# Kernel tuning notes

Measured on AMD Instinct MI355X. Metric: run time of the kernel, lower is better.

Reference implementation:

```python
import math
import jax, jax.numpy as jnp
from jax import lax
import numpy as np

D_MODEL = 1024
BATCH = 4
SEQ = 8192
DEPTH = 1
DEC_BATCH = 32
DEC_SEQ = 4
PAST_LEN = 16384

DN_HEADS = 4
DN_DK = 128
DN_DV = 128
CONV_W = 4
DN_CHUNK = 64
DN_QK = DN_HEADS * DN_DK
DN_V = DN_HEADS * DN_DV
CONV_DIM = 2 * DN_QK + DN_V
SW_GROUPS = ((128, 1), (512, 4), (2048, 16))
SW_HEADS = 4
SW_DH = 64
SW_W = SW_HEADS * SW_DH
SW_BLOCK = 128
IN_SIZES = (DN_QK, DN_QK, DN_V, DN_HEADS, DN_HEADS, DN_V) + (SW_W,) * (3 * len(SW_GROUPS))
IN_DIM = sum(IN_SIZES)
MIX_OUT = DN_V + SW_W
MEM_LEN = 256
MEM_HEADS = 4
MEM_DH = D_MODEL // MEM_HEADS
PEER_HEADS = 8
PEER_NKEYS = 128
PEER_N = PEER_NKEYS * PEER_NKEYS
PEER_DQ = 256
PEER_DHALF = PEER_DQ // 2
PEER_TOPK = 16
PEER_BLOCK = 128
NORM_EPS = 1e-6


F32 = jnp.float32


def rmsnorm(x, g):
    xf = x.astype(F32)
    y = xf * lax.rsqrt(jnp.mean(xf * xf, axis=-1, keepdims=True) + NORM_EPS)
    return (y * g.astype(F32)).astype(x.dtype)


def l2norm(x):
    xf = x.astype(F32)
    return xf * lax.rsqrt(jnp.sum(xf * xf, axis=-1, keepdims=True) + NORM_EPS)


def short_conv(x, buf, w):
    t = x.shape[1]
    xp = jnp.concatenate([buf.astype(x.dtype), x], axis=1)
    y = xp[:, 0:t] * w[0]
    for j in range(1, CONV_W):
        y = y + xp[:, j:j + t] * w[j]
    return jax.nn.silu(y), xp[:, t:]


def gated_delta_rule(q, k, v, g, beta, s0):
    bn, t, nh, dk = q.shape
    dv = v.shape[-1]
    c = DN_CHUNK
    pad = (-t) % c
    nc = (t + pad) // c

    def prep(a):
        a = jnp.pad(a, [(0, 0), (0, pad)] + [(0, 0)] * (a.ndim - 2))
        a = a.reshape((bn, nc, c) + a.shape[2:])
        return jnp.moveaxis(a, 3, 2)

    q, k, v, g, beta = prep(q), prep(k), prep(v), prep(g), prep(beta)
    gc = jnp.cumsum(g, axis=-1)
    idx = jnp.arange(c)
    causal = idx[:, None] >= idx[None, :]
    strict = idx[:, None] > idx[None, :]
    gam = jnp.exp(jnp.where(causal, gc[..., :, None] - gc[..., None, :], -jnp.inf))
    kb = k * beta[..., None]
    lmat = jnp.where(strict, jnp.einsum('bnhik,bnhjk->bnhij', kb, k) * gam, 0.0)
    eye = jnp.broadcast_to(jnp.eye(c, dtype=F32), lmat.shape)
    rhs = jnp.concatenate([v * beta[..., None], kb * jnp.exp(gc)[..., None]], axis=-1)
    sol = lax.linalg.triangular_solve(eye + lmat, rhs, left_side=True, lower=True, unit_diagonal=True)
    u0, wk = sol[..., :dv], sol[..., dv:]
    aqk = jnp.where(causal, jnp.einsum('bnhik,bnhjk->bnhij', q, k) * gam, 0.0)
    qg = q * jnp.exp(gc)[..., None]
    kd = k * jnp.exp(gc[..., -1:] - gc)[..., None]
    dlast = jnp.exp(gc[..., -1])

    def step(s, xs):
        u0_c, w_c, aqk_c, qg_c, kd_c, dl_c = xs
        u = u0_c - jnp.einsum('bhck,bhkv->bhcv', w_c, s)
        o = jnp.einsum('bhck,bhkv->bhcv', qg_c, s) + jnp.einsum('bhij,bhjv->bhiv', aqk_c, u)
        s = s * dl_c[..., None, None] + jnp.einsum('bhck,bhcv->bhkv', kd_c, u)
        return s, o

    xs = (jnp.moveaxis(u0, 1, 0), jnp.moveaxis(wk, 1, 0), jnp.moveaxis(aqk, 1, 0),
          jnp.moveaxis(qg, 1, 0), jnp.moveaxis(kd, 1, 0), jnp.moveaxis(dlast, 1, 0))
    s_fin, o = lax.scan(step, s0, xs)
    o = jnp.moveaxis(o, 0, 1)
    o = jnp.moveaxis(o, 2, 3).reshape(bn, nc * c, nh, dv)[:, :t]
    return o, s_fin


def deltanet_group(qa, ka, va, ag, bg, z, conv_buf, s0, conv_w, a_log, dt_bias, g_onorm):
    bn, t, _ = qa.shape
    act, conv_new = short_conv(jnp.concatenate([qa, ka, va], axis=-1), conv_buf, conv_w)
    q, k, v = jnp.split(act, [DN_QK, 2 * DN_QK], axis=-1)
    q = l2norm(q.reshape(bn, t, DN_HEADS, DN_DK)) * (DN_DK ** -0.5)
    k = l2norm(k.reshape(bn, t, DN_HEADS, DN_DK))
    v = v.reshape(bn, t, DN_HEADS, DN_DV).astype(F32)
    beta = jax.nn.sigmoid(bg.astype(F32))
    g = -jnp.exp(a_log.astype(F32)) * jax.nn.softplus(ag.astype(F32) + dt_bias.astype(F32))
    o, s_new = gated_delta_rule(q, k, v, g, beta, s0.astype(F32))
    o = rmsnorm(o, g_onorm) * jax.nn.silu(z.reshape(bn, t, DN_HEADS, DN_DV).astype(F32))
    return o.reshape(bn, t, DN_V).astype(qa.dtype), conv_new, s_new.astype(qa.dtype)


def dilated_prompt(q, k, v, window, dil):
    bn, t, nh, dh = q.shape
    ln = t // dil
    nb = -(-ln // SW_BLOCK)
    lp = nb * SW_BLOCK
    span = window // dil

    def sub(a):
        a = a.reshape(bn, ln, dil, nh, dh).transpose(0, 2, 1, 3, 4)
        a = jnp.pad(a, ((0, 0), (0, 0), (0, lp - ln), (0, 0), (0, 0)))
        return a.reshape(bn, dil, nb, SW_BLOCK, nh, dh)

    def band(a):
        prev = jnp.pad(a, ((0, 0), (0, 0), (1, 0), (0, 0), (0, 0), (0, 0)))[:, :, :-1]
        return jnp.concatenate([prev, a], axis=3)

    qs = sub(q)
    kk, vv = band(sub(k)), band(sub(v))
    s = jnp.einsum('brnqhc,brnkhc->brnhqk', qs, kk, preferred_element_type=F32) * (dh ** -0.5)
    qi = jnp.arange(SW_BLOCK)[:, None]
    ki = jnp.arange(2 * SW_BLOCK)[None, :]
    dist = SW_BLOCK + qi - ki
    kpos = (jnp.arange(nb)[:, None, None] - 1) * SW_BLOCK + ki[None]
    mask = (dist >= 0) & (dist <= span) & (kpos >= 0)
    s = jnp.where(mask[None, None, :, None], s, -jnp.inf)
    lse = jax.nn.logsumexp(s, axis=-1)
    p = jnp.exp(s - lse[..., None])
    o = jnp.einsum('brnhqk,brnkhc->brnqhc', p, vv.astype(F32))
    o = o.reshape(bn, dil, lp, nh, dh)[:, :, :ln].transpose(0, 2, 1, 3, 4).reshape(bn, t, nh, dh)
    lse = lse.transpose(0, 1, 2, 4, 3).reshape(bn, dil, lp, nh)[:, :, :ln]
    lse = lse.transpose(0, 2, 1, 3).reshape(bn, t, nh)
    return o, lse


def dilated_sample(q, k, v, buf, window, dil):
    bn, tn, nh, dh = q.shape
    wb = buf.shape[1]
    kc = jnp.concatenate([buf[:, :, 0].astype(k.dtype), k], axis=1)
    vc = jnp.concatenate([buf[:, :, 1].astype(v.dtype), v], axis=1)
    m = jnp.arange(window // dil + 1)
    j = wb + jnp.arange(tn)[:, None] - m[None, :] * dil
    valid = j >= 0
    jc = jnp.clip(j, 0)
    kg = kc[:, jc]
    vg = vc[:, jc]
    s = jnp.einsum('bthc,btmhc->bhtm', q, kg, preferred_element_type=F32) * (dh ** -0.5)
    s = jnp.where(valid[None, None], s, -jnp.inf)
    lse = jax.nn.logsumexp(s, axis=-1)
    p = jnp.exp(s - lse[..., None])
    o = jnp.einsum('bhtm,btmhc->bthc', p, vg.astype(F32))
    new_buf = jnp.stack([kc, vc], axis=2)[:, -min(window, wb + tn):]
    return o, lse.transpose(0, 2, 1), new_buf


def token_mixer(a, conv_buf, s0, wins, w_in, conv_w, a_log, dt_bias, g_onorm, w_out):
    bn, t, _ = a.shape
    proj = a @ w_in
    parts = jnp.split(proj, [int(o) for o in np.cumsum(IN_SIZES)[:-1]], axis=-1)
    qa, ka, va, ag, bg, z = parts[:6]
    sw = parts[6:]
    if conv_buf is None:
        conv_buf = jnp.zeros((bn, CONV_W - 1, CONV_DIM), a.dtype)
    if s0 is None:
        s0 = jnp.zeros((bn, DN_HEADS, DN_DK, DN_DV), F32)
    o_dn, conv_new, s_new = deltanet_group(qa, ka, va, ag, bg, z, conv_buf, s0,
                                           conv_w, a_log, dt_bias, g_onorm)
    outs, lses, wins_new = [], [], []
    for gi, (win, dil) in enumerate(SW_GROUPS):
        q, k, v = [p.reshape(bn, t, SW_HEADS, SW_DH) for p in sw[3 * gi:3 * gi + 3]]
        if wins is None:
            o, l = dilated_prompt(q, k, v, win, dil)
            nbuf = jnp.stack([k, v], axis=2)[:, -min(win, t):]
        else:
            o, l, nbuf = dilated_sample(q, k, v, wins[gi], win, dil)
        outs.append(o)
        lses.append(l)
        wins_new.append(nbuf)
    wgt = jax.nn.softmax(jnp.stack(lses, axis=0), axis=0)
    o_sw = jnp.sum(wgt[..., None] * jnp.stack(outs, axis=0), axis=0).reshape(bn, t, SW_W)
    y = jnp.concatenate([o_dn, o_sw.astype(a.dtype)], axis=-1) @ w_out
    return y, conv_new, s_new, wins_new


def memory_kv(mem, g_memkv, w_mkv):
    bn = mem.shape[0]
    return (rmsnorm(mem, g_memkv) @ w_mkv).reshape(bn, MEM_LEN, 2, MEM_HEADS, MEM_DH)


def mem_attend(c, kv, w_mq, w_mo):
    bn, t, _ = c.shape
    q = (c @ w_mq).reshape(bn, t, MEM_HEADS, MEM_DH)
    s = jnp.einsum('bthc,bmhc->bhtm', q, kv[:, :, 0], preferred_element_type=F32) * (MEM_DH ** -0.5)
    p = jax.nn.softmax(s, axis=-1)
    o = jnp.einsum('bhtm,bmhc->bthc', p, kv[:, :, 1].astype(F32))
    return o.reshape(bn, t, MEM_HEADS * MEM_DH).astype(c.dtype) @ w_mo


def peer(f, w_pq, sub_keys, expert_u, expert_v):
    bn, t, d = f.shape
    n = bn * t
    pad = (-n) % PEER_BLOCK
    flat = jnp.pad(f.reshape(n, d), ((0, pad), (0, 0))).reshape(-1, PEER_BLOCK, d)

    def block(xb):
        q = (xb @ w_pq).reshape(PEER_BLOCK, PEER_HEADS, 2, PEER_DHALF)
        s = jnp.einsum('thpc,hpnc->thpn', q, sub_keys, preferred_element_type=F32)
        sv, si = lax.top_k(s, PEER_TOPK)
        cand = sv[:, :, 0, :, None] + sv[:, :, 1, None, :]
        cv, ci = lax.top_k(cand.reshape(PEER_BLOCK, PEER_HEADS, PEER_TOPK * PEER_TOPK), PEER_TOPK)
        i1 = jnp.take_along_axis(si[:, :, 0], ci // PEER_TOPK, axis=-1)
        i2 = jnp.take_along_axis(si[:, :, 1], ci % PEER_TOPK, axis=-1)
        eid = i1 * PEER_NKEYS + i2
        gate = jax.nn.softmax(cv, axis=-1)
        hid = jax.nn.gelu(jnp.einsum('thkd,td->thk', expert_u[eid], xb, preferred_element_type=F32))
        out = jnp.einsum('thk,thkd->td', gate * hid, expert_v[eid].astype(F32))
        return out.astype(f.dtype)

    out = lax.map(block, flat)
    return out.reshape(-1, d)[:n].reshape(bn, t, d)


def layer(h, conv_buf, s0, wins, kv, g_mix, w_in, conv_w, a_log, dt_bias, g_onorm, w_out,
          g_memq, w_mq, w_mo, g_ffn, w_pq, sub_keys, expert_u, expert_v):
    mix, conv_new, s_new, wins_new = token_mixer(rmsnorm(h, g_mix), conv_buf, s0, wins, w_in,
                                                 conv_w, a_log, dt_bias, g_onorm, w_out)
    h = h + mix
    h = h + mem_attend(rmsnorm(h, g_memq), kv, w_mq, w_mo)
    h = h + peer(rmsnorm(h, g_ffn), w_pq, sub_keys, expert_u, expert_v)
    return h, conv_new, s_new, wins_new


def setup_inputs(seed: int = 0) -> dict:
    key = jax.random.key(seed)
    ks = iter(jax.random.split(key, 40))

    def nrm(shape, scale):
        return jax.random.normal(next(ks), shape, F32) * scale

    def gain(shape):
# ... rest of the reference not shown
```

## Files before the change

### kernel.hip

```cpp
#include <hip/hip_runtime.h>
#include <hip/hip_cooperative_groups.h>
#include <cstdio>
namespace cg = cooperative_groups;

typedef unsigned short u16;
typedef __attribute__((ext_vector_type(8))) short bf16x8;
typedef __attribute__((ext_vector_type(4))) float f32x4;
typedef __attribute__((ext_vector_type(2))) __bf16 bf2_t;

#define DI __device__ __forceinline__
#define MFMA(a, b, c) __builtin_amdgcn_mfma_f32_16x16x32_bf16((a), (b), (c), 0, 0, 0)

constexpr int MP = 32768, MS = 128, MT = 32896;
constexpr int NP = 4352;
constexpr int SEQ = 8192;
constexpr float EPS = 1e-6f;
constexpr size_t DN_ITEM = 73728;

constexpr size_t O_YP = 0, O_YS = 33554432, O_PDELTA = 33685504, O_PCONV = 33947648, O_PW1 = 33966080,
                 O_PW2 = 34228224, O_PW3 = 35276800, O_PMEM = 39471104, O_SDELTA = 41568256, O_SCONV = 43665408,
                 O_SW1 = 43812864, O_SW2 = 45910016, O_SW3 = 54298624;

struct Params {
  const float *x_prompt, *x_sample, *state_delta, *state_conv, *cw1, *cw2, *cw3, *cache_mem, *mem_prompt;
  const float *g_mix, *w_in, *conv_w, *a_log, *dt_bias, *g_onorm, *w_out, *g_memq, *g_memkv, *w_mq, *w_mkv, *w_mo;
  const float *g_ffn, *w_pq, *sub_keys, *expert_u, *expert_v, *g_final;
  float* out;
  u16 *WtIn, *WtOut, *WtMq, *WtMkv, *WtMo, *WtPq, *subkb, *Amem;
  unsigned char* E8;
  float* rs;
  float *gb, *ssq1, *ssq2, *dl;
  u16 *Kb, *VTf;
  u16* proj;
  float *h1, *h2;
  u16* pq;
  char* dnops;
  u16 *A0, *A1, *qb, *attn, *A2;
  int* eid;
  float* gate;
  u16 *vT, *osw, *odn, *Amix;
  float* lse;
};

#define AS1 __attribute__((address_space(1)))
template <typename T> DI T* G(T* q) { return q; }
typedef const bf16x8 AS1* gb8p;
typedef const u16 AS1* gu16p;
typedef __attribute__((ext_vector_type(4))) unsigned u32x4;
DI u16 f2bf(float x) { unsigned u = __float_as_uint(x); u += 0x7fffu + ((u >> 16) & 1u); return (u16)(u >> 16); }
DI float bf2f(u16 h) { return __uint_as_float(((unsigned)h) << 16); }
DI unsigned pack2(float a, float b) { return (unsigned)f2bf(a) | ((unsigned)f2bf(b) << 16); }
DI float bflo(unsigned d) { return __uint_as_float(d << 16); }
DI float bfhi(unsigned d) { return __uint_as_float(d & 0xffff0000u); }
DI bf16x8 pack8(f32x4 a, f32x4 b) {
  uint4 r; r.x = pack2(a[0], a[1]); r.y = pack2(a[2], a[3]); r.z = pack2(b[0], b[1]); r.w = pack2(b[2], b[3]);
  return __builtin_bit_cast(bf16x8, r);
}
DI float wave_sum(float v) {
#pragma unroll
  for (int o = 32; o > 0; o >>= 1) v += __shfl_xor(v, o);
  return v;
}
DI float wave_max(float v) {
#pragma unroll
  for (int o = 32; o > 0; o >>= 1) v = fmaxf(v, __shfl_xor(v, o));
  return v;
}
DI float siluf(float x) { return x / (1.f + __expf(-x)); }
DI float geluf(float x) { return 0.5f * x * (1.f + tanhf(0.7978845608028654f * (x + 0.044715f * x * x * x))); }
DI int permk(int kg, int j) { return (j < 4) ? (kg * 4 + j) : (16 + kg * 4 + (j - 4)); }
DI void cvt8(const float* __restrict__ s, u16* __restrict__ d) {
  float4 a = *(const float4*)s, b = *(const float4*)(s + 4);
  uint4 r; r.x = pack2(a.x, a.y); r.y = pack2(a.z, a.w); r.z = pack2(b.x, b.y); r.w = pack2(b.z, b.w);
  *(uint4*)d = r;
}
DI unsigned ordf(float f) { unsigned u = __float_as_uint(f); return (u & 0x80000000u) ? ~u : (u | 0x80000000u); }
DI float unordf(unsigned k) { unsigned u = (k & 0x80000000u) ? (k & 0x7fffffffu) : ~k; return __uint_as_float(u); }
DI unsigned umax(unsigned a, unsigned b) { return a > b ? a : b; }
template <typename T> DI T sel4(int L, T a, T b, T c, T d) { return L == 0 ? a : (L == 1 ? b : (L == 2 ? c : d)); }

#define AS3 __attribute__((address_space(3)))
template <int MODE, int K>
DI void gemm_tile(const Params& p, const u16* __restrict__ A, int lda, const u16* __restrict__ Bt, int tm, int tn,
                          char* smem) {
  const int tid = threadIdx.x, lane = tid & 63, w = tid >> 6;
  const int wm = w >> 1, wn = w & 1, r = lane & 15, kg = lane >> 4;
  f32x4 acc[8][4];
#pragma unroll
  for (int i = 0; i < 8; ++i)
#pragma unroll
    for (int j = 0; j < 4; ++j) acc[i][j] = (f32x4){0.f, 0.f, 0.f, 0.f};
  const int lr = lane >> 2, lkg = (lane & 3) ^ (lane >> 4);
  gu16p gA[4], gB[2];
#pragma unroll
  for (int i = 0; i < 4; ++i) gA[i] = (gu16p)A + (size_t)(tm * 256 + (w * 4 + i) * 16 + lr) * lda + lkg * 8;
#pragma unroll
  for (int i = 0; i < 2; ++i) gB[i] = (gu16p)Bt + (size_t)(tn * 128 + (w * 2 + i) * 16 + lr) * K + lkg * 8;
  const int frag_off = r * 64 + ((kg ^ (r >> 2)) * 16);
  __syncthreads();
#pragma unroll
  for (int i = 0; i < 4; ++i)
    __builtin_amdgcn_global_load_lds((const unsigned AS1*)(gA[i]), (unsigned AS3*)(smem + (w * 4 + i) * 1024), 16, 0, 0);
#pragma unroll
  for (int i = 0; i < 2; ++i)
    __builtin_amdgcn_global_load_lds((const unsigned AS1*)(gB[i]), (unsigned AS3*)(smem + 16384 + (w * 2 + i) * 1024), 16, 0, 0);
#pragma unroll 2
  for (int k = 0; k < K / 32; ++k) {
    __syncthreads();
    if (k + 1 < K / 32) {
      char* st = smem + ((k + 1) & 1) * 24576;
#pragma unroll
      for (int i = 0; i < 4; ++i)
        __builtin_amdgcn_global_load_lds((const unsigned AS1*)(gA[i] + (k + 1) * 32), (unsigned AS3*)(st + (w * 4 + i) * 1024), 16, 0, 0);
#pragma unroll
      for (int i = 0; i < 2; ++i)
        __builtin_amdgcn_global_load_lds((const unsigned AS1*)(gB[i] + (k + 1) * 32), (unsigned AS3*)(st + 16384 + (w * 2 + i) * 1024), 16, 0, 0);
    }
    const char* sa = smem + (k & 1) * 24576;
    const char* sb = sa + 16384;
    bf16x8 af[8], bfr[4];
#pragma unroll
    for (int i = 0; i < 8; ++i) af[i] = *(const bf16x8*)(sa + (wm * 8 + i) * 1024 + frag_off);
#pragma unroll
    for (int i = 0; i < 4; ++i) bfr[i] = *(const bf16x8*)(sb + (wn * 4 + i) * 1024 + frag_off);
#pragma unroll
    for (int mt = 0; mt < 8; ++mt)
#pragma unroll
      for (int nt = 0; nt < 4; ++nt) acc[mt][nt] = MFMA(bfr[nt], af[mt], acc[mt][nt]);
  }
#pragma unroll
  for (int mt = 0; mt < 8; ++mt) {
    const int row = tm * 256 + wm * 128 + mt * 16 + r;
    if (tm * 256 + wm * 128 + mt * 16 >= ((MODE == 1) ? 1024 : MT)) continue;
    float rs = 1.f, ssq = 0.f;
    if (MODE == 3) rs = rsqrtf(p.ssq1[row] * (1.f / 1024.f) + EPS);
    if (MODE == 5) rs = rsqrtf(p.ssq2[row] * (1.f / 1024.f) + EPS);
#pragma unroll
    for (int nt = 0; nt < 4; ++nt) {
      const int col = tn * 128 + wn * 64 + nt * 16 + kg * 4;
      f32x4 v = acc[mt][nt];
      if (MODE == 0) {
        uint2 o; o.x = pack2(v[0], v[1]); o.y = pack2(v[2], v[3]);
        *(uint2*)&p.proj[(size_t)row * NP + col] = o;
      } else if (MODE == 1) {
        *(float4*)&p.out[O_PMEM + (size_t)row * 2048 + col] = make_float4(v[0], v[1], v[2], v[3]);
      } else if (MODE == 2 || MODE == 4) {
        float4 rsd;
        const float* gn;
        if (MODE == 2) {
          rsd = (row < MP) ? *(const float4*)&p.x_prompt[(size_t)row * 1024 + col] : *(const float4*)&p.x_sample[(size_t)(row - MP) * 1024 + col];
          gn = p.g_memq;
        } else {
          rsd = *(const float4*)&p.h1[(size_t)row * 1024 + col];
          gn = p.g_ffn;
        }
        float4 h = make_float4(rsd.x + v[0], rsd.y + v[1], rsd.z + v[2], rsd.w + v[3]);
        float4 g4 = *(const float4*)&gn[col];
        ssq += h.x * h.x + h.y * h.y + h.z * h.z + h.w * h.w;
        uint2 o; o.x = pack2(h.x * g4.x, h.y * g4.y); o.y = pack2(h.z * g4.z, h.w * g4.w);
        if (MODE == 2) { *(float4*)&p.h1[(size_t)row * 1024 + col] = h; *(uint2*)&p.A1[(size_t)row * 1024 + col] = o; }
        else { *(float4*)&p.h2[(size_t)row * 1024 + col] = h; *(uint2*)&p.A2[(size_t)row * 1024 + col] = o; }
      } else if (MODE == 3) {
        uint2 o; o.x = pack2(v[0] * rs, v[1] * rs); o.y = pack2(v[2] * rs, v[3] * rs);
        *(uint2*)&p.qb[(size_t)row * 1024 + col] = o;
      } else {
        uint2 o; o.x = pack2(v[0] * rs, v[1] * rs); o.y = pack2(v[2] * rs, v[3] * rs);
        *(uint2*)&p.pq[(size_t)row * 2048 + col] = o;
      }
    }
    if (MODE == 2 || MODE == 4) {
      ssq += __shfl_xor(ssq, 16);
      ssq += __shfl_xor(ssq, 32);
      if (kg == 0) atomicAdd((MODE == 2) ? &p.ssq1[row] : &p.ssq2[row], ssq);
    }
  }
}

template <int MODE, int K>
DI void gemm_tile128(const Params& p, const u16* __restrict__ A, int lda, const u16* __restrict__ Bt, int tm, int tn,
                          char* smem) {
  const int tid = threadIdx.x, lane = tid & 63, w = tid >> 6;
  const int wm = w >> 1, wn = w & 1, r = lane & 15, kg = lane >> 4;
  f32x4 acc[4][4];
#pragma unroll
  for (int i = 0; i < 4; ++i)
#pragma unroll
    for (int j = 0; j < 4; ++j) acc[i][j] = (f32x4){0.f, 0.f, 0.f, 0.f};
  const int lr = lane >> 2, lkg = (lane & 3) ^ (lane >> 4);
  gu16p gA[4], gB[4];
#pragma unroll
  for (int i = 0; i < 4; ++i) {
    const int sub = w * 4 + i, mt = sub >> 1, ks = sub & 1;
    gA[i] = (gu16p)A + (size_t)(tm * 128 + mt * 16 + lr) * lda + ks * 32 + lkg * 8;
    gB[i] = (gu16p)Bt + (size_t)(tn * 128 + mt * 16 + lr) * K + ks * 32 + lkg * 8;
  }
  const int frag_off = r * 64 + ((kg ^ (r >> 2)) * 16);
  __syncthreads();
#pragma unroll
  for (int i = 0; i < 4; ++i) {
    __builtin_amdgcn_global_load_lds((const unsigned AS1*)(gA[i]), (unsigned AS3*)(smem + (w * 4 + i) * 1024), 16, 0, 0);
    __builtin_amdgcn_global_load_lds((const unsigned AS1*)(gB[i]), (unsigned AS3*)(smem + 16384 + (w * 4 + i) * 1024), 16, 0, 0);
  }
#pragma unroll 2
  for (int k = 0; k < K / 64; ++k) {
    __syncthreads();
    if (k + 1 < K / 64) {
      char* st = smem + ((k + 1) & 1) * 32768;
#pragma unroll
      for (int i = 0; i < 4; ++i) {
        __builtin_amdgcn_global_load_lds((const unsigned AS1*)(gA[i] + (k + 1) * 64), (unsigned AS3*)(st + (w * 4 + i) * 1024), 16, 0, 0);
        __builtin_amdgcn_global_load_lds((const unsigned AS1*)(gB[i] + (k + 1) * 64), (unsigned AS3*)(st + 16384 + (w * 4 + i) * 1024), 16, 0, 0);
      }
    }
    const char* sa = smem + (k & 1) * 32768;
    const char* sb = sa + 16384;
#pragma unroll
    for (int ks = 0; ks < 2; ++ks) {
      bf16x8 af[4], bfr[4];
#pragma unroll
      for (int i = 0; i < 4; ++i) {
        af[i] = *(const bf16x8*)(sa + ((wm * 4 + i) * 2 + ks) * 1024 + frag_off);
        bfr[i] = *(const bf16x8*)(sb + ((wn * 4 + i) * 2 + ks) * 1024 + frag_off);
      }
#pragma unroll
      for (int mt = 0; mt < 4; ++mt)
#pragma unroll
        for (int nt = 0; nt < 4; ++nt) acc[mt][nt] = MFMA(bfr[nt], af[mt], acc[mt][nt]);
    }
  }
#pragma unroll
  for (int mt = 0; mt < 4; ++mt) {
    const int row = tm * 128 + wm * 64 + mt * 16 + r;
    float rs = 1.f, ssq = 0.f;
    if (MODE == 3) rs = rsqrtf(p.ssq1[row] * (1.f / 1024.f) + EPS);
    if (MODE == 5) rs = rsqrtf(p.ssq2[row] * (1.f / 1024.f) + EPS);
#pragma unroll
    for (int nt = 0; nt < 4; ++nt) {
      const int col = tn * 128 + wn * 64 + nt * 16 + kg * 4;
      f32x4 v = acc[mt][nt];
      if (MODE == 0) {
        uint2 o; o.x = pack2(v[0], v[1]); o.y = pack2(v[2], v[3]);
        *(uint2*)&p.proj[(size_t)row * NP + col] = o;
      } else if (MODE == 1) {
        *(float4*)&p.out[O_PMEM + (size_t)row * 2048 + col] = make_float4(v[0], v[1], v[2], v[3]);
      } else if (MODE == 2 || MODE == 4) {
        float4 rsd;
        const float* gn;
        if (MODE == 2) {
          rsd = (row < MP) ? *(const float4*)&p.x_prompt[(size_t)row * 1024 + col] : *(const float4*)&p.x_sample[(size_t)(row - MP) * 1024 + col];
          gn = p.g_memq;
        } else {
          rsd = *(const float4*)&p.h1[(size_t)row * 1024 + col];
          gn = p.g_ffn;
        }
        float4 h = make_float4(rsd.x + v[0], rsd.y + v[1], rsd.z + v[2], rsd.w + v[3]);
        float4 g4 = *(const float4*)&gn[col];
        ssq += h.x * h.x + h.y * h.y + h.z * h.z + h.w * h.w;
        uint2 o; o.x = pack2(h.x * g4.x, h.y * g4.y); o.y = pack2(h.z * g4.z, h.w * g4.w);
        if (MODE == 2) { *(float4*)&p.h1[(size_t)row * 1024 + col] = h; *(uint2*)&p.A1[(size_t)row * 1024 + col] = o; }
        else { *(float4*)&p.h2[(size_t)row * 1024 + col] = h; *(uint2*)&p.A2[(size_t)row * 1024 + col] = o; }
      } else if (MODE == 3) {
        uint2 o; o.x = pack2(v[0] * rs, v[1] * rs); o.y = pack2(v[2] * rs, v[3] * rs);
        *(uint2*)&p.qb[(size_t)row * 1024 + col] = o;
      } else {
        uint2 o; o.x = pack2(v[0] * rs, v[1] * rs); o.y = pack2(v[2] * rs, v[3] * rs);
        *(uint2*)&p.pq[(size_t)row * 2048 + col] = o;
      }
    }
    if (MODE == 2 || MODE == 4) {
      ssq += __shfl_xor(ssq, 16);
      ssq += __shfl_xor(ssq, 32);
      if (kg == 0) atomicAdd((MODE == 2) ? &p.ssq1[row] : &p.ssq2[row], ssq);
    }
  }
}

DI bool xcd_tile(int it, int nM, int nN, int& tm, int& tn) {
  const int per = gridDim.x >> 3;
  const int xcd = blockIdx.x & 7, li = blockIdx.x >> 3;
  const int i = (it * 8 + xcd) * per + li;
  if (i >= nM * nN) return false;
  const int panel = i / (8 * nN), within = i - panel * 8 * nN;
  const int rows = (nM - panel * 8) < 8 ? (nM - panel * 8) : 8;
  tn = within / rows;
  tm = panel * 8 + (within - tn * rows);
  return true;
}

DI void tr_tile(const float* __restrict__ W, int ldw, int nsrc0, u16* __restrict__ Wt, int K, int k0, int n0, float* tile) {
  const int tid = threadIdx.x;
  const int n = tid & 63, kq = tid >> 6;
  __syncthreads();
#pragma unroll
  for (int i = 0; i < 16; ++i) { int kk = kq + 4 * i; tile[kk * 65 + n] = W[(size_t)(k0 + kk) * ldw + nsrc0 + n]; }
  __syncthreads();
  const int nn = tid >> 2, ks = (tid & 3) * 16;
  unsigned o[8];
#pragma unroll
  for (int i = 0; i < 8; ++i) o[i] = pack2(tile[(ks + 2 * i) * 65 + nn], tile[(ks + 2 * i + 1) * 65 + nn]);
  u16* d = Wt + (size_t)(n0 + nn) * K + k0 + ks;
  *(uint4*)d = make_uint4(o[0], o[1], o[2], o[3]);
  *(uint4*)(d + 8) = make_uint4(o[4], o[5], o[6], o[7]);
}

DI void phase0(const Params& p, char* smem) {
  const int tid = threadIdx.x, lane = tid & 63, w = tid >> 6;
  const size_t gtid = (size_t)blockIdx.x * 256 + tid, gsz = (size_t)gridDim.x * 256;
  {
    const float* eu = p.expert_u;
    const float* ev = p.expert_v;
    unsigned char* e8 = p.E8;
    float* rsp = p.rs;
    const int sub = lane & 15, rq = lane >> 4;
    for (int er0 = (blockIdx.x * 4 + w) * 4; er0 < 32768; er0 += gridDim.x * 16) {
      const int er = er0 + rq;
      const float* src = (er < 16384) ? (eu + (size_t)er * 1024) : (ev + (size_t)(er - 16384) * 1024);
      float4 v[16];
      float am = 0.f;
#pragma unroll
      for (int i = 0; i < 16; ++i) {
        v[i] = *(const float4*)&src[(i >> 2) * 256 + sub * 16 + (i & 3) * 4];
        am = fmaxf(am, fmaxf(fmaxf(fabsf(v[i].x), fabsf(v[i].y)), fmaxf(fabsf(v[i].z), fabsf(v[i].w))));
      }
      am = fmaxf(am, __shfl_xor(am, 1)); am = fmaxf(am, __shfl_xor(am, 2));
      am = fmaxf(am, __shfl_xor(am, 4)); am = fmaxf(am, __shfl_xor(am, 8));
      const float sc = (am > 0.f) ? 224.f / am : 1.f;
#pragma unroll
      for (int c = 0; c < 4; ++c) {
        int o[4];
#pragma unroll
        for (int i = 0; i < 4; ++i) {
          const float4 t4 = v[c * 4 + i];
          int t = __builtin_amdgcn_cvt_pk_fp8_f32(t4.x * sc, t4.y * sc, 0, false);
          o[i] = __builtin_amdgcn_cvt_pk_fp8_f32(t4.z * sc, t4.w * sc, t, true);
        }
        *(uint4*)&e8[(size_t)er * 1024 + c * 256 + sub * 16] = make_uint4((unsigned)o[0], (unsigned)o[1], (unsigned)o[2], (unsigned)o[3]);
      }
      if (sub == 0) rsp[er] = (am > 0.f) ? am * (1.f / 224.f) : 1.f;
    }
  }
  for (size_t i = gtid; i < 262144 / 8; i += gsz) cvt8(p.sub_keys + i * 8, p.subkb + i * 8);
  for (size_t i = gtid; i < MT; i += gsz) { p.ssq1[i] = 0.f; p.ssq2[i] = 0.f; }
  float* wl = (float*)smem;
  __syncthreads();
// ... 854 lines not shown
  const int lane = threadIdx.x & 63, r = lane & 15, kg = lane >> 4;
  const int h = item & 7, row0 = (item >> 3) * 16;
  unsigned win[2][16];
#pragma unroll
  for (int pp = 0; pp < 2; ++pp) {
    bf16x8 qf[4];
#pragma unroll
    for (int ks = 0; ks < 4; ++ks) qf[ks] = *(const bf16x8*)&p.pq[(size_t)(row0 + r) * 2048 + h * 256 + pp * 128 + ks * 32 + kg * 8];
    unsigned kk[32];
    const u16* sk = p.subkb + (size_t)(h * 2 + pp) * 16384;
#pragma unroll
    for (int mt = 0; mt < 8; ++mt) {
      f32x4 a = (f32x4){0.f, 0.f, 0.f, 0.f};
#pragma unroll
      for (int ks = 0; ks < 4; ++ks) {
        bf16x8 kf = *(const bf16x8*)&sk[(mt * 16 + r) * 128 + ks * 32 + kg * 8];
        a = MFMA(kf, qf[ks], a);
      }
#pragma unroll
      for (int j = 0; j < 4; ++j) kk[mt * 4 + j] = (ordf(a[j]) & ~127u) | (unsigned)(mt * 16 + kg * 4 + j);
    }
#pragma unroll
    for (int rr = 0; rr < 16; ++rr) {
      unsigned m = 0;
#pragma unroll
      for (int i = 0; i < 32; ++i) m = umax(m, kk[i]);
      m = umax(m, (unsigned)__shfl_xor((int)m, 16));
      m = umax(m, (unsigned)__shfl_xor((int)m, 32));
      win[pp][rr] = m;
#pragma unroll
      for (int i = 0; i < 32; ++i) kk[i] = (kk[i] == m) ? 0u : kk[i];
    }
  }
  float f0[16], f1[16];
#pragma unroll
  for (int i = 0; i < 16; ++i) { f0[i] = unordf(win[0][i] & ~127u); f1[i] = unordf(win[1][i] & ~127u); }
  unsigned cand[13];
#define CAND(s, a0, b0, a1, b1, a2, b2, a3, b3)                                                         \
  {                                                                                                     \
    float va = sel4(kg, f0[a0], f0[a1], f0[a2], f0[(a3) < 0 ? 0 : (a3)]);                                \
    float vb = sel4(kg, f1[b0], f1[b1], f1[b2], f1[(b3) < 0 ? 0 : (b3)]);                                \
    unsigned id = sel4(kg, (unsigned)((a0) * 16 + (b0)), (unsigned)((a1) * 16 + (b1)), (unsigned)((a2) * 16 + (b2)), (unsigned)(((a3) < 0 ? 0 : (a3)) * 16 + ((b3) < 0 ? 0 : (b3)))); \
    unsigned key = (ordf(va + vb) & ~255u) | id;                                                        \
    if ((a3) < 0) key = (kg == 3) ? 0u : key;                                                           \
    cand[s] = key;                                                                                      \
  }
  CAND(0, 0, 0, 0, 13, 2, 0, 6, 1)
  CAND(1, 0, 1, 0, 14, 2, 1, 7, 0)
  CAND(2, 0, 2, 0, 15, 2, 2, 7, 1)
  CAND(3, 0, 3, 1, 0, 2, 3, 8, 0)
  CAND(4, 0, 4, 1, 1, 2, 4, 9, 0)
  CAND(5, 0, 5, 1, 2, 3, 0, 10, 0)
  CAND(6, 0, 6, 1, 3, 3, 1, 11, 0)
  CAND(7, 0, 7, 1, 4, 3, 2, 12, 0)
  CAND(8, 0, 8, 1, 5, 3, 3, 13, 0)
  CAND(9, 0, 9, 1, 6, 4, 2, 14, 0)
  CAND(10, 0, 10, 1, 7, 5, 0, 15, 0)
  CAND(11, 0, 11, 4, 0, 5, 1, -1, -1)
  CAND(12, 0, 12, 4, 1, 6, 0, -1, -1)
#undef CAND
  unsigned w2[16];
#pragma unroll
  for (int rr = 0; rr < 16; ++rr) {
    unsigned m = 0;
#pragma unroll
    for (int i = 0; i < 13; ++i) m = umax(m, cand[i]);
    m = umax(m, (unsigned)__shfl_xor((int)m, 16));
    m = umax(m, (unsigned)__shfl_xor((int)m, 32));
    w2[rr] = m;
#pragma unroll
    for (int i = 0; i < 13; ++i) cand[i] = (cand[i] == m) ? 0u : cand[i];
  }
  if (kg == 0) {
#pragma unroll
    for (int i = 0; i < 16; ++i) { lds[r * 32 + i] = win[0][i] & 127u; lds[r * 32 + 16 + i] = win[1][i] & 127u; }
  }
  __builtin_amdgcn_s_waitcnt(0);
  __builtin_amdgcn_wave_barrier();
  const float cv0 = unordf(w2[0] & ~255u);
  float sum = 0.f;
#pragma unroll
  for (int rr = 0; rr < 16; ++rr) sum += __expf(unordf(w2[rr] & ~255u) - cv0);
  const float inv = 1.f / sum;
  const size_t ob = ((size_t)(row0 + r) * 8 + h) * 16;
#pragma unroll
  for (int q = 0; q < 4; ++q) {
    const unsigned wk = sel4(kg, w2[q], w2[4 + q], w2[8 + q], w2[12 + q]);
    const int a = (wk >> 4) & 15, bb = wk & 15;
    const int i1 = (int)lds[r * 32 + a], i2 = (int)lds[r * 32 + 16 + bb];
    p.eid[ob + kg * 4 + q] = i1 * 128 + i2;
    p.gate[ob + kg * 4 + q] = __expf(unordf(wk & ~255u) - cv0) * inv;
  }
  __builtin_amdgcn_wave_barrier();
}

typedef __attribute__((ext_vector_type(2))) float f32x2;
DI float dot16_fp8(u32x4 u, const float* x, float c) {
  const unsigned d[4] = {u[0], u[1], u[2], u[3]};
#pragma unroll
  for (int i = 0; i < 4; ++i) {
    f32x2 a = __builtin_amdgcn_cvt_pk_f32_fp8((int)d[i], false);
    f32x2 b = __builtin_amdgcn_cvt_pk_f32_fp8((int)d[i], true);
    c += a[0] * x[4 * i] + a[1] * x[4 * i + 1] + b[0] * x[4 * i + 2] + b[1] * x[4 * i + 3];
  }
  return c;
}
DI void axpy16_fp8(float* o, float w, u32x4 u) {
  const unsigned d[4] = {u[0], u[1], u[2], u[3]};
#pragma unroll
  for (int i = 0; i < 4; ++i) {
    f32x2 a = __builtin_amdgcn_cvt_pk_f32_fp8((int)d[i], false);
    f32x2 b = __builtin_amdgcn_cvt_pk_f32_fp8((int)d[i], true);
    o[4 * i] += w * a[0]; o[4 * i + 1] += w * a[1]; o[4 * i + 2] += w * b[0]; o[4 * i + 3] += w * b[1];
  }
}

DI void peer_expert_wave(const Params& p, int row) {
  const int lane = __builtin_amdgcn_mbcnt_hi(-1, __builtin_amdgcn_mbcnt_lo(-1, 0));
  float xf[16];
  {
    const uint4 x0 = *(const uint4*)&G(p.A2)[(size_t)row * 1024 + lane * 16];
    const uint4 x1 = *(const uint4*)&G(p.A2)[(size_t)row * 1024 + lane * 16 + 8];
    xf[0] = bflo(x0.x); xf[1] = bfhi(x0.x); xf[2] = bflo(x0.y); xf[3] = bfhi(x0.y);
    xf[4] = bflo(x0.z); xf[5] = bfhi(x0.z); xf[6] = bflo(x0.w); xf[7] = bfhi(x0.w);
    xf[8] = bflo(x1.x); xf[9] = bfhi(x1.x); xf[10] = bflo(x1.y); xf[11] = bfhi(x1.y);
    xf[12] = bflo(x1.z); xf[13] = bfhi(x1.z); xf[14] = bflo(x1.w); xf[15] = bfhi(x1.w);
  }
  const float r2 = rsqrtf(p.ssq2[row] * (1.f / 1024.f) + EPS);
  const unsigned char AS1* EU8 = (const unsigned char AS1*)p.E8;
  const unsigned char AS1* EV8 = (const unsigned char AS1*)p.E8 + (size_t)16384 * 1024;
  float out[16];
#pragma unroll
  for (int i = 0; i < 16; ++i) out[i] = 0.f;
#pragma unroll 1
  for (int bt = 0; bt < 2; ++bt) {
    const int eidv = G(p.eid)[(size_t)row * 128 + bt * 64 + lane];
    const float gv = G(p.gate)[(size_t)row * 128 + bt * 64 + lane];
    const float rsu = G(p.rs)[eidv], rsv = G(p.rs)[16384 + eidv];
    float part[64];
#pragma unroll
    for (int e = 0; e < 64; ++e) {
      const int id = __builtin_amdgcn_readlane(eidv, e);
      const u32x4 u = *(const u32x4 AS1*)(EU8 + (size_t)id * 1024 + lane * 16);
      part[e] = dot16_fp8(u, xf, 0.f);
    }
#pragma unroll
    for (int off = 32; off > 0; off >>= 1) {
      const bool up = (lane & off) != 0;
#pragma unroll
      for (int i = 0; i < off; ++i) {
        const float a = part[i], bq = part[i + off];
        const float send = up ? a : bq, keep = up ? bq : a;
        part[i] = keep + __shfl_xor(send, off);
      }
    }
    const float wv = gv * geluf(part[0] * r2 * rsu) * rsv;
#pragma unroll 8
    for (int e = 0; e < 64; ++e) {
      const int id = __builtin_amdgcn_readlane(eidv, e);
      const float we = __int_as_float(__builtin_amdgcn_readlane(__float_as_int(wv), e));
      const u32x4 v = *(const u32x4 AS1*)(EV8 + (size_t)id * 1024 + lane * 16);
      axpy16_fp8(out, we, v);
    }
  }
  const float* hr = G(p.h2) + (size_t)row * 1024 + lane * 16;
  float hv[16];
  float ss = 0.f;
#pragma unroll
  for (int i = 0; i < 4; ++i) {
    float4 t = *(const float4*)&hr[i * 4];
    hv[4 * i] = t.x + out[4 * i]; hv[4 * i + 1] = t.y + out[4 * i + 1]; hv[4 * i + 2] = t.z + out[4 * i + 2]; hv[4 * i + 3] = t.w + out[4 * i + 3];
    ss += hv[4 * i] * hv[4 * i] + hv[4 * i + 1] * hv[4 * i + 1] + hv[4 * i + 2] * hv[4 * i + 2] + hv[4 * i + 3] * hv[4 * i + 3];
  }
  ss = wave_sum(ss);
  const float rsn = rsqrtf(ss * (1.f / 1024.f) + EPS);
  float* y = ((row < MP) ? (G(p.out) + O_YP + (size_t)row * 1024) : (G(p.out) + O_YS + (size_t)(row - MP) * 1024)) + lane * 16;
#pragma unroll
  for (int i = 0; i < 4; ++i) {
    float4 g4 = *(const float4*)&p.g_final[lane * 16 + i * 4];
    *(float4*)&y[i * 4] = make_float4(hv[4 * i] * rsn * g4.x, hv[4 * i + 1] * rsn * g4.y, hv[4 * i + 2] * rsn * g4.z, hv[4 * i + 3] * rsn * g4.w);
  }
}

DI void peer_u_wave(const Params& p, int row, float* wl  ) {
  const int lane = __builtin_amdgcn_mbcnt_hi(-1, __builtin_amdgcn_mbcnt_lo(-1, 0));
  float xf[16];
  {
    const u32x4 x0 = *(const u32x4 AS1*)((const u16 AS1*)p.A2 + (size_t)row * 1024 + lane * 16);
    const u32x4 x1 = *(const u32x4 AS1*)((const u16 AS1*)p.A2 + (size_t)row * 1024 + lane * 16 + 8);
    xf[0] = bflo(x0[0]); xf[1] = bfhi(x0[0]); xf[2] = bflo(x0[1]); xf[3] = bfhi(x0[1]);
    xf[4] = bflo(x0[2]); xf[5] = bfhi(x0[2]); xf[6] = bflo(x0[3]); xf[7] = bfhi(x0[3]);
    xf[8] = bflo(x1[0]); xf[9] = bfhi(x1[0]); xf[10] = bflo(x1[1]); xf[11] = bfhi(x1[1]);
    xf[12] = bflo(x1[2]); xf[13] = bfhi(x1[2]); xf[14] = bflo(x1[3]); xf[15] = bfhi(x1[3]);
  }
  const float r2 = rsqrtf(((const float AS1*)p.ssq2)[row] * (1.f / 1024.f) + EPS);
  const unsigned char AS1* EU8 = (const unsigned char AS1*)p.E8;
  const float AS1* rsp = (const float AS1*)p.rs;
#pragma unroll 1
  for (int bt = 0; bt < 2; ++bt) {
    const int eidv = ((const int AS1*)p.eid)[(size_t)row * 128 + bt * 64 + lane];
    const float gv = ((const float AS1*)p.gate)[(size_t)row * 128 + bt * 64 + lane];
    const float rsu = rsp[eidv], rsv = rsp[16384 + eidv];
    float part[64];
#pragma unroll
    for (int e = 0; e < 64; ++e) {
      const int id = __builtin_amdgcn_readlane(eidv, e);
      const u32x4 u = *(const u32x4 AS1*)(EU8 + (size_t)id * 1024 + lane * 16);
      part[e] = dot16_fp8(u, xf, 0.f);
    }
#pragma unroll
    for (int off = 32; off > 0; off >>= 1) {
      const bool up = (lane & off) != 0;
#pragma unroll
      for (int i = 0; i < off; ++i) {
        const float a = part[i], bq = part[i + off];
        const float send = up ? a : bq, keep = up ? bq : a;
        part[i] = keep + __shfl_xor(send, off);
      }
    }
    wl[bt * 64 + lane] = gv * geluf(part[0] * r2 * rsu) * rsv;
  }
}

DI void peer_v_group(const Params& p, int gw, int nw, int g, const float* wlw  ) {
  const int lane = __builtin_amdgcn_mbcnt_hi(-1, __builtin_amdgcn_mbcnt_lo(-1, 0));
  const unsigned char AS1* EV8 = (const unsigned char AS1*)p.E8 + (size_t)16384 * 1024;
  float out[4][16];
  int e0[4], e1[4];
  float w0[4], w1[4];
  bool valid[4];
#pragma unroll
  for (int ts = 0; ts < 4; ++ts) {
    const int k = g * 4 + ts;
    const int row = gw + k * nw;
    valid[ts] = row < MT;
#pragma unroll
    for (int i = 0; i < 16; ++i) out[ts][i] = 0.f;
    e0[ts] = 0x7fffffff; e1[ts] = 0x7fffffff; w0[ts] = 0.f; w1[ts] = 0.f;
    if (valid[ts]) {
      e0[ts] = ((const int AS1*)p.eid)[(size_t)row * 128 + lane];
      e1[ts] = ((const int AS1*)p.eid)[(size_t)row * 128 + 64 + lane];
      w0[ts] = wlw[k * 128 + lane];
      w1[ts] = wlw[k * 128 + 64 + lane];
    }
  }
#pragma unroll 1
  for (int r = 0; r < 8; ++r) {
#pragma unroll
    for (int ts = 0; ts < 4; ++ts) {
      unsigned long long m0 = __ballot((e0[ts] >> 11) == r);
      unsigned long long m1 = __ballot((e1[ts] >> 11) == r);
      while ((m0 | m1) != 0ull) {
        u32x4 v[8];
        float we[8];
#pragma unroll
        for (int k = 0; k < 8; ++k) {
          we[k] = 0.f;
          v[k] = (u32x4){0u, 0u, 0u, 0u};
          if ((m0 | m1) != 0ull) {
            int l, id;
            if (m0 != 0ull) {
              l = __builtin_ctzll(m0); m0 &= m0 - 1ull;
              id = __builtin_amdgcn_readlane(e0[ts], l);
              we[k] = __int_as_float(__builtin_amdgcn_readlane(__float_as_int(w0[ts]), l));
            } else {
              l = __builtin_ctzll(m1); m1 &= m1 - 1ull;
              id = __builtin_amdgcn_readlane(e1[ts], l);
              we[k] = __int_as_float(__builtin_amdgcn_readlane(__float_as_int(w1[ts]), l));
            }
            v[k] = *(const u32x4 AS1*)(EV8 + (size_t)id * 1024 + lane * 16);
          }
        }
#pragma unroll
        for (int k = 0; k < 8; ++k) axpy16_fp8(out[ts], we[k], v[k]);
      }
    }
  }
#pragma unroll
  for (int ts = 0; ts < 4; ++ts) {
    if (!valid[ts]) continue;
    const int row = gw + (g * 4 + ts) * nw;
    const float AS1* hr = (const float AS1*)p.h2 + (size_t)row * 1024 + lane * 16;
    float hv[16];
    float ss = 0.f;
#pragma unroll
    for (int i = 0; i < 4; ++i) {
      f32x4 t = *(const f32x4 AS1*)&hr[i * 4];
      hv[4 * i] = t[0] + out[ts][4 * i]; hv[4 * i + 1] = t[1] + out[ts][4 * i + 1]; hv[4 * i + 2] = t[2] + out[ts][4 * i + 2]; hv[4 * i + 3] = t[3] + out[ts][4 * i + 3];
      ss += hv[4 * i] * hv[4 * i] + hv[4 * i + 1] * hv[4 * i + 1] + hv[4 * i + 2] * hv[4 * i + 2] + hv[4 * i + 3] * hv[4 * i + 3];
    }
    ss = wave_sum(ss);
    const float rsn = rsqrtf(ss * (1.f / 1024.f) + EPS);
    float AS1* y = ((row < MP) ? ((float AS1*)p.out + O_YP + (size_t)row * 1024) : ((float AS1*)p.out + O_YS + (size_t)(row - MP) * 1024)) + lane * 16;
#pragma unroll
    for (int i = 0; i < 4; ++i) {
      f32x4 g4 = *(const f32x4 AS1*)&((const float AS1*)p.g_final)[lane * 16 + i * 4];
      f32x4 o;
      o[0] = hv[4 * i] * rsn * g4[0]; o[1] = hv[4 * i + 1] * rsn * g4[1]; o[2] = hv[4 * i + 2] * rsn * g4[2]; o[3] = hv[4 * i + 3] * rsn * g4[3];
      *(f32x4 AS1*)&y[i * 4] = o;
    }
  }
}

__global__ void __launch_bounds__(256, 2) mega(Params pk) {
  __shared__ __attribute__((aligned(16))) char smem[65536];
  __shared__ Params sp;
  cg::grid_group grid = cg::this_grid();
  const int w = threadIdx.x >> 6;
  if (threadIdx.x == 0) sp = pk;
  __syncthreads();
  const Params& p = sp;
#ifndef DBL
#define DBL -1
#endif
#define REP(ph) for (int rp_ = 0; rp_ < ((DBL == (ph)) ? 2 : 1); ++rp_)
  REP(0) { phase0(p, smem); if (DBL == 0) grid.sync(); }
  grid.sync();
  REP(1) {
    int tm, tn;
    for (int it = 0; it * (int)gridDim.x < 129 * 34; ++it)
      if (xcd_tile(it, 129, 34, tm, tn)) gemm_tile<0, 1024>(p, p.A0, 1024, p.WtIn, tm, tn, smem);
    for (int u = blockIdx.x; u < 64; u += gridDim.x) gemm_tile<1, 1024>(p, p.Amem, 1024, p.WtMkv, u / 16, u % 16, smem);
  }
  grid.sync();
  REP(2) { phase2(p, smem); if (DBL == 2) grid.sync(); }
  grid.sync();
  REP(3) { phase3(p, smem); if (DBL == 3) grid.sync(); }
  grid.sync();
  REP(4) phase4(p);
  grid.sync();
  { int tm, tn; for (int it = 0; it * (int)gridDim.x < 257 * 8; ++it) if (xcd_tile(it, 257, 8, tm, tn)) gemm_tile128<2, 768>(p, p.Amix, 768, p.WtOut, tm, tn, smem); }
  grid.sync();
  REP(6) { int tm, tn; for (int it = 0; it * (int)gridDim.x < 257 * 8; ++it) if (xcd_tile(it, 257, 8, tm, tn)) gemm_tile128<3, 1024>(p, p.A1, 1024, p.WtMq, tm, tn, smem); }
  sample_state_copy(p);
  grid.sync();
  REP(7) phase7(p, smem);
  grid.sync();
  { int tm, tn; for (int it = 0; it * (int)gridDim.x < 257 * 8; ++it) if (xcd_tile(it, 257, 8, tm, tn)) gemm_tile128<4, 1024>(p, p.attn, 1024, p.WtMo, tm, tn, smem); }
  grid.sync();
  REP(9) { int tm, tn; for (int it = 0; it * (int)gridDim.x < 129 * 16; ++it) if (xcd_tile(it, 129, 16, tm, tn)) gemm_tile<5, 1024>(p, p.A2, 1024, p.WtPq, tm, tn, smem); }
  grid.sync();
  REP(10) {
    unsigned* lds = (unsigned*)smem + w * 512;
    for (int it = blockIdx.x * 4 + w; it < 2056 * 8; it += gridDim.x * 4) peer_topk_wave(p, it, lds);
  }
  grid.sync();
  REP(11) {
    const int gw = blockIdx.x * 4 + w, nw = gridDim.x * 4;
    float* wlw = (float*)smem + w * (17 * 128);
    __syncthreads();
    for (int k = 0; gw + k * nw < MT && k < 17; ++k) peer_u_wave(p, gw + k * nw, wlw + k * 128);
    __builtin_amdgcn_s_waitcnt(0xc07f);
    __builtin_amdgcn_wave_barrier();
    for (int g = 0; (g * 4) * nw + gw < MT && g < 5; ++g) peer_v_group(p, gw, nw, g, wlw);
  }
}

extern "C" void kernel_launch(void* const* d_in, const int* in_sizes, int n_in, void* d_out, int out_size, void* d_ws, size_t ws_size,
                              hipStream_t stream) {
  static int grid_blocks = 0;
  if (!grid_blocks) {
    int dev = 0, cus = 0, per_cu = 0;
    (void)hipGetDevice(&dev);
    (void)hipDeviceGetAttribute(&cus, hipDeviceAttributeMultiprocessorCount, dev);
    (void)hipOccupancyMaxActiveBlocksPerMultiprocessor(&per_cu, mega, 256, 0);
    if (per_cu > 2) per_cu = 2;
    if (per_cu < 1) per_cu = 1;
    grid_blocks = cus * per_cu;
  }
  Params p{};
  const float* const* in = (const float* const*)d_in;
  p.x_prompt = in[0]; p.x_sample = in[1]; p.state_delta = in[2]; p.state_conv = in[3]; p.cw1 = in[4]; p.cw2 = in[5]; p.cw3 = in[6];
  p.cache_mem = in[7]; p.mem_prompt = in[8]; p.g_mix = in[9]; p.w_in = in[10]; p.conv_w = in[11]; p.a_log = in[12]; p.dt_bias = in[13];
  p.g_onorm = in[14]; p.w_out = in[15]; p.g_memq = in[16]; p.g_memkv = in[17]; p.w_mq = in[18]; p.w_mkv = in[19]; p.w_mo = in[20];
  p.g_ffn = in[21]; p.w_pq = in[22]; p.sub_keys = in[23]; p.expert_u = in[24]; p.expert_v = in[25]; p.g_final = in[26];
  p.out = (float*)d_out;
  char* ws = (char*)d_ws;
  size_t off = 0;
  auto take = [&](size_t bytes) { char* r = ws + off; off += (bytes + 255) & ~(size_t)255; return r; };
  p.WtIn = (u16*)take((size_t)NP * 1024 * 2);
  p.WtOut = (u16*)take((size_t)1024 * 768 * 2);
  p.WtMq = (u16*)take((size_t)1024 * 1024 * 2);
  p.WtMkv = (u16*)take((size_t)2048 * 1024 * 2);
  p.WtMo = (u16*)take((size_t)1024 * 1024 * 2);
  p.WtPq = (u16*)take((size_t)2048 * 1024 * 2);
  p.subkb = (u16*)take((size_t)262144 * 2);
  p.E8 = (unsigned char*)take((size_t)32768 * 1024);
  p.rs = (float*)take((size_t)32768 * 4);
  p.Amem = (u16*)take((size_t)1024 * 1024 * 2);
  p.gb = (float*)take((size_t)MT * 8 * 4);
  p.ssq1 = (float*)take((size_t)MT * 4);
  p.ssq2 = (float*)take((size_t)MT * 4);
  p.dl = (float*)take(2048 * 4);
  p.Kb = (u16*)take((size_t)16 * 65536 * 2);
  p.VTf = (u16*)take((size_t)16 * 65536 * 2);
  char* regA = take((size_t)MT * NP * 2);
  char* regB = take((size_t)2048 * DN_ITEM);
  p.proj = (u16*)regA;
  p.h1 = (float*)regA;
  p.h2 = (float*)(regA + (size_t)MT * 1024 * 4);
  p.pq = (u16*)regA;
  p.dnops = regB;
  p.A0 = (u16*)regB;
  p.A1 = (u16*)regB;
  p.qb = (u16*)(regB + (size_t)MT * 1024 * 2);
  p.attn = (u16*)regB;
  p.A2 = (u16*)(regB + (size_t)MT * 1024 * 2);
  p.eid = (int*)regB;
  p.gate = (float*)(regB + (size_t)MT * 128 * 4);
  char* ob = (char*)d_out;
  p.vT = (u16*)ob;
  p.osw = (u16*)(ob + (size_t)3 * MP * 256 * 2);
  p.lse = (float*)(ob + (size_t)3 * MP * 256 * 2 + (size_t)3 * MT * 256 * 2);
  char* sb = ob + O_SW3 * 4;
  p.odn = (u16*)sb;
  p.Amix = (u16*)(sb + (size_t)MT * 512 * 2);
  if (off > ws_size) { fprintf(stderr, "workspace too small: need %zu have %zu\n", off, ws_size); return; }
  void* args[] = {&p};
  hipError_t e = hipLaunchCooperativeKernel((void*)mega, dim3(grid_blocks), dim3(256), args, 0, stream);
  if (e != hipSuccess) fprintf(stderr, "coop launch failed: %s (grid %d)\n", hipGetErrorString(e), grid_blocks);
}
```

Measured before the change: 3.990 ms.

## Replace cooperative grid.sync with hierarchical per-XCD atomic barrier

Swaps the cooperative-groups grid barrier between phases for a custom two-level barrier. Blocks first arrive on a per-XCD counter, and one representative per XCD then arrives on a top-level counter, with generation words used for release. The goal is to cut the cost of the dozen grid-wide syncs by reducing contention on a single atomic and limiting cross-die traffic. The barrier adds spin-timeout escape logic and a memset before each launch, which carries correctness risk if memory fences or counting are off.

```diff
diff --git a/kernel.hip b/kernel.hip
--- a/kernel.hip
+++ b/kernel.hip
@@ -40,6 +40,9 @@
   float* gate;
   u16 *vT, *osw, *odn, *Amix;
   float* lse;
+  unsigned* bar;
+  int never;
+  int pad_;
 };
 
 #define AS1 __attribute__((address_space(1)))
@@ -1500,49 +1503,116 @@
   }
 }
 
+
+#define XB_TMO      128
+#define XB_XCNT(j)  (256  + 64 * (j))
+#define XB_XSUB(j)  (1280 + 64 * (j))
+#define XB_XGEN(j)  (2304 + 64 * (j))
+#define XB_TOP      3328
+#define XB_TOPGEN   3392
+#define XCD_BAR_WORDS 3456
+#define XB_SPIN_CAP (1u << 18)
+#define LAS __attribute__((address_space(3)))
+DI unsigned xb_ld(unsigned* q) { return __hip_atomic_load(q, __ATOMIC_RELAXED, __HIP_MEMORY_SCOPE_AGENT); }
+DI unsigned xb_add(unsigned* q, unsigned v) { return __hip_atomic_fetch_add(q, v, __ATOMIC_RELAXED, __HIP_MEMORY_SCOPE_AGENT); }
+DI unsigned xb_xcc_id() { return (unsigned)__builtin_amdgcn_s_getreg((3 << 11) | 20) & 0xFu; }
+#define XB_SPIN(cond, bar) do { unsigned _sp = 0; while (cond) { __builtin_amdgcn_s_sleep(1); \
+    if ((++_sp & 255u) == 0u) { if (xb_ld(&(bar)[XB_TMO])) break; if (_sp > XB_SPIN_CAP) { atomicAdd(&(bar)[XB_TMO], 1u); break; } } } } while (0)
+struct XcdBarrier { unsigned* bar; unsigned x; volatile LAS unsigned* st; };
+DI XcdBarrier xcd_barrier_post(unsigned* bar, volatile LAS unsigned* st) {
+  XcdBarrier b; b.bar = bar; b.x = xb_xcc_id(); b.st = st;
+  if (threadIdx.x == 0) (void)xb_add(&bar[XB_XCNT(b.x)], 1u);
+  return b;
+}
+DI void xcd_barrier_complete(unsigned* bar, unsigned x, unsigned& nloc, unsigned& nx) {
+  const unsigned G = gridDim.x * gridDim.y * gridDim.z;
+  unsigned sum, cnt, mine, sp = 0u;
+  for (;;) {
+    sum = 0u; cnt = 0u; mine = 0u;
+#pragma unroll
+    for (unsigned j = 0; j < 16; ++j) { const unsigned c = xb_ld(&bar[XB_XCNT(j)]); sum += c; cnt += (c > 0u) ? 1u : 0u; mine = (j == x) ? c : mine; }
+    if (sum == G) break;
+    __builtin_amdgcn_s_sleep(1);
+    if ((++sp & 255u) == 0u) { if (xb_ld(&bar[XB_TMO])) break; if (sp > XB_SPIN_CAP) { atomicAdd(&bar[XB_TMO], 1u); break; } }
+  }
+  nloc = mine > 0u ? mine : 1u; nx = cnt > 0u ? cnt : 1u;
+}
+DI void xcd_barrier(const XcdBarrier& b) {
+  asm volatile("s_waitcnt vmcnt(0)" ::: "memory");
+  __syncthreads();
+  if (threadIdx.x == 0) {
+    unsigned* bar = b.bar;
+    __builtin_amdgcn_s_waitcnt(0);
+    unsigned nloc = b.st[0], nx = b.st[1];
+    if (nloc == 0u) { xcd_barrier_complete(bar, b.x, nloc, nx); b.st[0] = nloc; b.st[1] = nx; }
+    const unsigned old = xb_add(&bar[XB_XSUB(b.x)], 1u);
+    const unsigned gen = old / nloc;
+    if (old + 1u == (gen + 1u) * nloc) {
+      __builtin_amdgcn_fence(__ATOMIC_RELEASE, "agent");
+      asm volatile("s_waitcnt vmcnt(0)" ::: "memory");
+      const unsigned og = xb_add(&bar[XB_TOP], 1u);
+      const unsigned tg = og / nx;
+      if (og + 1u == (tg + 1u) * nx) xb_add(&bar[XB_TOPGEN], 1u);
+      else XB_SPIN(xb_ld(&bar[XB_TOPGEN]) == tg, bar);
+      __builtin_amdgcn_fence(__ATOMIC_ACQUIRE, "agent");
+      xb_add(&bar[XB_XGEN(b.x)], 1u);
+      asm volatile("s_waitcnt vmcnt(0)" ::: "memory");
+    } else {
+      XB_SPIN(xb_ld(&bar[XB_XGEN(b.x)]) == gen, bar);
+      __builtin_amdgcn_fence(__ATOMIC_ACQUIRE, "agent");
+      asm volatile("s_waitcnt vmcnt(0)" ::: "memory");
+    }
+  }
+  __syncthreads();
+}
+
 __global__ void __launch_bounds__(256, 2) mega(Params pk) {
   __shared__ __attribute__((aligned(16))) char smem[65536];
   __shared__ Params sp;
   cg::grid_group grid = cg::this_grid();
   const int w = threadIdx.x >> 6;
-  if (threadIdx.x == 0) sp = pk;
+  __shared__ uint4 xb_words;
+  if (threadIdx.x == 0) { sp = pk; xb_words = make_uint4(0u, 0u, 0u, 0u); }
   __syncthreads();
   const Params& p = sp;
+  XcdBarrier xb = xcd_barrier_post(p.bar, (volatile LAS unsigned*)&xb_words);
+  if (p.never) grid.sync();
+#define GSYNC() xcd_barrier(xb)
 #ifndef DBL
 #define DBL -1
 #endif
 #define REP(ph) for (int rp_ = 0; rp_ < ((DBL == (ph)) ? 2 : 1); ++rp_)
   REP(0) { phase0(p, smem); if (DBL == 0) grid.sync(); }
-  grid.sync();
+  GSYNC();
   REP(1) {
     int tm, tn;
     for (int it = 0; it * (int)gridDim.x < 129 * 34; ++it)
       if (xcd_tile(it, 129, 34, tm, tn)) gemm_tile<0, 1024>(p, p.A0, 1024, p.WtIn, tm, tn, smem);
     for (int u = blockIdx.x; u < 64; u += gridDim.x) gemm_tile<1, 1024>(p, p.Amem, 1024, p.WtMkv, u / 16, u % 16, smem);
   }
-  grid.sync();
+  GSYNC();
   REP(2) { phase2(p, smem); if (DBL == 2) grid.sync(); }
-  grid.sync();
+  GSYNC();
   REP(3) { phase3(p, smem); if (DBL == 3) grid.sync(); }
-  grid.sync();
+  GSYNC();
   REP(4) phase4(p);
-  grid.sync();
+  GSYNC();
   { int tm, tn; for (int it = 0; it * (int)gridDim.x < 257 * 8; ++it) if (xcd_tile(it, 257, 8, tm, tn)) gemm_tile128<2, 768>(p, p.Amix, 768, p.WtOut, tm, tn, smem); }
-  grid.sync();
+  GSYNC();
   REP(6) { int tm, tn; for (int it = 0; it * (int)gridDim.x < 257 * 8; ++it) if (xcd_tile(it, 257, 8, tm, tn)) gemm_tile128<3, 1024>(p, p.A1, 1024, p.WtMq, tm, tn, smem); }
   sample_state_copy(p);
-  grid.sync();
+  GSYNC();
   REP(7) phase7(p, smem);
-  grid.sync();
+  GSYNC();
   { int tm, tn; for (int it = 0; it * (int)gridDim.x < 257 * 8; ++it) if (xcd_tile(it, 257, 8, tm, tn)) gemm_tile128<4, 1024>(p, p.attn, 1024, p.WtMo, tm, tn, smem); }
-  grid.sync();
+  GSYNC();
   REP(9) { int tm, tn; for (int it = 0; it * (int)gridDim.x < 129 * 16; ++it) if (xcd_tile(it, 129, 16, tm, tn)) gemm_tile<5, 1024>(p, p.A2, 1024, p.WtPq, tm, tn, smem); }
-  grid.sync();
+  GSYNC();
   REP(10) {
     unsigned* lds = (unsigned*)smem + w * 512;
     for (int it = blockIdx.x * 4 + w; it < 2056 * 8; it += gridDim.x * 4) peer_topk_wave(p, it, lds);
   }
-  grid.sync();
+  GSYNC();
   REP(11) {
     const int gw = blockIdx.x * 4 + w, nw = gridDim.x * 4;
     float* wlw = (float*)smem + w * (17 * 128);
@@ -1613,7 +1683,11 @@
   char* sb = ob + O_SW3 * 4;
   p.odn = (u16*)sb;
   p.Amix = (u16*)(sb + (size_t)MT * 512 * 2);
+  p.bar = (unsigned*)take((size_t)XCD_BAR_WORDS * 4);
+  p.never = 0;
+  p.pad_ = 0;
   if (off > ws_size) { fprintf(stderr, "workspace too small: need %zu have %zu\n", off, ws_size); return; }
+  (void)hipMemsetAsync(p.bar, 0, (size_t)XCD_BAR_WORDS * 4, stream);
   void* args[] = {&p};
   hipError_t e = hipLaunchCooperativeKernel((void*)mega, dim3(grid_blocks), dim3(256), args, 0, stream);
   if (e != hipSuccess) fprintf(stderr, "coop launch failed: %s (grid %d)\n", hipGetErrorString(e), grid_blocks);
```

Measured after the change: 3.480 ms. 12.8% less time.
